# Kernel optimization log

Hardware: AMD Instinct MI355X
Metric: run time of the kernel (lower is better)

The kernel has to match this reference:

```python
"""Two layers of a hybrid causal decoder trunk with parallel head groups (Hymba-style).

Each layer (sandwich RMSNorm around every sub-layer, post-norm output added to the residual):
  h = h + 1/2 * postnorm(SwiGLU_1(prenorm(h)))                      # macaron half-step FFN
  z = prenorm(h) @ W_in  -> columns split among three mixers:
        A: stick-breaking attention, 6 heads x 128 (strictly causal, no positions)
        B: S5 diagonal complex SSM, 512 channels = 32 groups x 16, 64-dim complex state per group, GELU+GLU
        C: differential attention, 6 heads (q/k 2x64, v 128) + shared T5 relative bias
  h = h + postnorm(concat(A, B, C) @ W_out)
  h = h + 1/2 * postnorm(SwiGLU_2(prenorm(h)))                      # macaron half-step FFN

Input x: (BATCH, SEQ, D_MODEL) float32. Output: (BATCH, SEQ, D_MODEL).
"""
import math
import jax, jax.numpy as jnp
from jax import lax

D_MODEL = 2048
BATCH = 4
SEQ = 2048
DEPTH = 2

HEAD_DIM = 128
SB_HEADS = 6
SB_WIDTH = SB_HEADS * HEAD_DIM
SSM_CH_PER_GROUP = 16
SSM_GROUPS = 32
SSM_WIDTH = SSM_GROUPS * SSM_CH_PER_GROUP
SSM_STATE = 64
DIFF_HEADS = 6
DIFF_QK_DIM = HEAD_DIM // 2
DIFF_QK_WIDTH = DIFF_HEADS * 2 * DIFF_QK_DIM
DIFF_WIDTH = DIFF_HEADS * HEAD_DIM
MIX_WIDTH = SB_WIDTH + SSM_WIDTH + DIFF_WIDTH
IN_SPLIT_SIZES = (SB_WIDTH, SB_WIDTH, SB_WIDTH, SSM_WIDTH, DIFF_QK_WIDTH, DIFF_QK_WIDTH, DIFF_WIDTH)
IN_COLS = 3 * SB_WIDTH + SSM_WIDTH + 2 * DIFF_QK_WIDTH + DIFF_WIDTH
D_FF = 5632
FFN_RESIDUAL_WEIGHT = 0.5
NUM_BUCKETS = 32
MAX_DISTANCE = 128
Q_BLOCK = 128
NORM_EPS = 1e-6
DT_MIN = 1e-3
DT_MAX = 1e-1


def rms_norm(x, g):
    xf = x.astype(jnp.float32)
    y = xf * lax.rsqrt(jnp.mean(xf * xf, axis=-1, keepdims=True) + NORM_EPS)
    return (y * g.astype(jnp.float32)).astype(x.dtype)


def swiglu(x, w_gate, w_up, w_down):
    return (jax.nn.silu(x @ w_gate) * (x @ w_up)) @ w_down


def split_heads(t, n_heads, d):
    b, s, _ = t.shape
    return t.reshape(b, s, n_heads, d).transpose(0, 2, 1, 3)


def to_blocks(t):
    b, h, s, d = t.shape
    return jnp.moveaxis(t.reshape(b, h, s // Q_BLOCK, Q_BLOCK, d), 2, 0)


def from_blocks(t):
    nb, b, h, q, d = t.shape
    return jnp.transpose(t, (1, 0, 3, 2, 4)).reshape(b, nb * q, h * d)


def t5_bucket(q_pos, k_pos):
    n = jnp.maximum(q_pos[:, None] - k_pos[None, :], 0)
    max_exact = NUM_BUCKETS // 2
    nf = jnp.maximum(n, 1).astype(jnp.float32)
    large = max_exact + (jnp.log(nf / max_exact) / math.log(MAX_DISTANCE / max_exact)
                         * (NUM_BUCKETS - max_exact)).astype(jnp.int32)
    large = jnp.minimum(large, NUM_BUCKETS - 1)
    return jnp.where(n < max_exact, n, large)


def stick_breaking_attention(q, k, v):
    s = q.shape[2]
    scale = 1.0 / math.sqrt(HEAD_DIM)
    k_pos = jnp.arange(s, dtype=jnp.int32)

    def block(args):
        qb, q0 = args
        z = jnp.einsum('bhqd,bhkd->bhqk', qb, k, preferred_element_type=jnp.float32) * scale
        q_pos = q0 + jnp.arange(Q_BLOCK, dtype=jnp.int32)
        mask = k_pos[None, :] < q_pos[:, None]
        log_beta = jax.nn.log_sigmoid(z)
        log_keep = jnp.where(mask, jax.nn.log_sigmoid(-z), 0.0)
        between = lax.cumsum(log_keep, axis=3, reverse=True) - log_keep
        weights = jnp.where(mask, jnp.exp(log_beta + between), 0.0)
        return jnp.einsum('bhqk,bhkd->bhqd', weights.astype(v.dtype), v)

    starts = jnp.arange(s // Q_BLOCK, dtype=jnp.int32) * Q_BLOCK
    return from_blocks(lax.map(block, (to_blocks(q), starts)))


def diff_attention(q1, q2, k1, k2, v, lam, rel_bias):
    s = q1.shape[2]
    scale = 1.0 / math.sqrt(DIFF_QK_DIM)
    k_pos = jnp.arange(s, dtype=jnp.int32)
    neg = jnp.finfo(jnp.float32).min

    def block(args):
        q1b, q2b, q0 = args
        q_pos = q0 + jnp.arange(Q_BLOCK, dtype=jnp.int32)
        bias = jnp.transpose(rel_bias[t5_bucket(q_pos, k_pos)], (2, 0, 1)).astype(jnp.float32)
        mask = k_pos[None, :] <= q_pos[:, None]

        def probs(qb, kk):
            logits = jnp.einsum('bhqd,bhkd->bhqk', qb, kk, preferred_element_type=jnp.float32) * scale + bias
            return jax.nn.softmax(jnp.where(mask, logits, neg), axis=-1)

        p = probs(q1b, k1) - lam * probs(q2b, k2)
        return jnp.einsum('bhqk,bhkd->bhqd', p.astype(v.dtype), v)

    starts = jnp.arange(s // Q_BLOCK, dtype=jnp.int32) * Q_BLOCK
    return from_blocks(lax.map(block, (to_blocks(q1), to_blocks(q2), starts)))


def s5_mixer(u, a_re, a_im, log_dt, b_re, b_im, c_re, c_im, d_skip, w_glu, b_glu):
    bsz, s, _ = u.shape
    f32 = jnp.float32
    uf = u.astype(f32).reshape(bsz, s, SSM_GROUPS, SSM_CH_PER_GROUP)
    ar, ai = a_re.astype(f32), a_im.astype(f32)
    dt = jnp.exp(log_dt.astype(f32))[:, None]
    mag = jnp.exp(ar * dt)
    lb_re, lb_im = mag * jnp.cos(ai * dt), mag * jnp.sin(ai * dt)
    den = ar * ar + ai * ai
    f_re = ((lb_re - 1.0) * ar + lb_im * ai) / den
    f_im = (lb_im * ar - (lb_re - 1.0) * ai) / den
    br, bi = b_re.astype(f32), b_im.astype(f32)
    bb_re = f_re[..., None] * br - f_im[..., None] * bi
    bb_im = f_re[..., None] * bi + f_im[..., None] * br
    bu_re = jnp.einsum('gpc,bsgc->bsgp', bb_re, uf)
    bu_im = jnp.einsum('gpc,bsgc->bsgp', bb_im, uf)
    el_re = jnp.broadcast_to(lb_re, (1, s, SSM_GROUPS, SSM_STATE))
    el_im = jnp.broadcast_to(lb_im, (1, s, SSM_GROUPS, SSM_STATE))

    def combine(e1, e2):
        a1r, a1i, b1r, b1i = e1
        a2r, a2i, b2r, b2i = e2
        return (a2r * a1r - a2i * a1i, a2r * a1i + a2i * a1r,
                a2r * b1r - a2i * b1i + b2r, a2r * b1i + a2i * b1r + b2i)

    _, _, x_re, x_im = lax.associative_scan(combine, (el_re, el_im, bu_re, bu_im), axis=1)
    y = (jnp.einsum('gcp,bsgp->bsgc', c_re.astype(f32), x_re)
         - jnp.einsum('gcp,bsgp->bsgc', c_im.astype(f32), x_im)
         + d_skip.astype(f32) * uf)
    y = jax.nn.gelu(y.reshape(bsz, s, SSM_WIDTH)).astype(u.dtype)
    return y * jax.nn.sigmoid(y @ w_glu + b_glu)


def setup_inputs(seed: int = 0) -> dict:
    key = jax.random.key(seed)
    keys = iter(jax.random.split(key, 48))

    def nrm(shape, scale):
        return jax.random.normal(next(keys), shape, jnp.float32) * scale

    def gain(shape):
        return 1.0 + nrm(shape, 0.02)

    L, D, F = DEPTH, D_MODEL, D_FF
    G, P, C = SSM_GROUPS, SSM_STATE, SSM_CH_PER_GROUP
    n_idx = jnp.arange(P, dtype=jnp.float32)
    inp = {}
    inp["x"] = nrm((BATCH, SEQ, D), 1.0)
    inp["ffn1_pre_g"] = gain((L, D))
    inp["ffn1_w_gate"] = nrm((L, D, F), D ** -0.5)
    inp["ffn1_w_up"] = nrm((L, D, F), D ** -0.5)
    inp["ffn1_w_down"] = nrm((L, F, D), F ** -0.5)
    inp["ffn1_post_g"] = gain((L, D))
    inp["mix_pre_g"] = gain((L, D))
    inp["w_in"] = nrm((L, D, IN_COLS), D ** -0.5)
    inp["ssm_a_re"] = -0.5 + nrm((L, G, P), 0.01)
    inp["ssm_a_im"] = math.pi * n_idx + nrm((L, G, P), 0.01)
    inp["ssm_log_dt"] = jax.random.uniform(next(keys), (L, G), jnp.float32,
                                           math.log(DT_MIN), math.log(DT_MAX))
    inp["ssm_b_re"] = nrm((L, G, P, C), (2 * C) ** -0.5)
    inp["ssm_b_im"] = nrm((L, G, P, C), (2 * C) ** -0.5)
    inp["ssm_c_re"] = nrm((L, G, C, P), (2 * P) ** -0.5)
    inp["ssm_c_im"] = nrm((L, G, C, P), (2 * P) ** -0.5)
    inp["ssm_d"] = nrm((L, G, C), 1.0)
    inp["ssm_w_glu"] = nrm((L, SSM_WIDTH, SSM_WIDTH), SSM_WIDTH ** -0.5)
    inp["ssm_b_glu"] = nrm((L, SSM_WIDTH), 0.02)
    inp["diff_lq1"] = nrm((L, DIFF_QK_DIM), 0.1)
    inp["diff_lk1"] = nrm((L, DIFF_QK_DIM), 0.1)
    inp["diff_lq2"] = nrm((L, DIFF_QK_DIM), 0.1)
    inp["diff_lk2"] = nrm((L, DIFF_QK_DIM), 0.1)
    inp["diff_subln_g"] = gain((L, HEAD_DIM))
    inp["rel_bias"] = nrm((NUM_BUCKETS, DIFF_HEADS), 0.5)
    inp["w_out"] = nrm((L, MIX_WIDTH, D), MIX_WIDTH ** -0.5)
    inp["mix_post_g"] = gain((L, D))
    inp["ffn2_pre_g"] = gain((L, D))
    inp["ffn2_w_gate"] = nrm((L, D, F), D ** -0.5)
    inp["ffn2_w_up"] = nrm((L, D, F), D ** -0.5)
    inp["ffn2_w_down"] = nrm((L, F, D), F ** -0.5)
    inp["ffn2_post_g"] = gain((L, D))
    return inp


def reference(x, ffn1_pre_g, ffn1_w_gate, ffn1_w_up, ffn1_w_down, ffn1_post_g,
              mix_pre_g, w_in, ssm_a_re, ssm_a_im, ssm_log_dt, ssm_b_re, ssm_b_im,
              ssm_c_re, ssm_c_im, ssm_d, ssm_w_glu, ssm_b_glu,
              diff_lq1, diff_lk1, diff_lq2, diff_lk2, diff_subln_g, rel_bias,
              w_out, mix_post_g,
              ffn2_pre_g, ffn2_w_gate, ffn2_w_up, ffn2_w_down, ffn2_post_g):
    split_points = [sum(IN_SPLIT_SIZES[:i + 1]) for i in range(len(IN_SPLIT_SIZES) - 1)]
    h = x
    for l in range(DEPTH):
        y = swiglu(rms_norm(h, ffn1_pre_g[l]), ffn1_w_gate[l], ffn1_w_up[l], ffn1_w_down[l])
        h = h + FFN_RESIDUAL_WEIGHT * rms_norm(y, ffn1_post_g[l])

        xn = rms_norm(h, mix_pre_g[l])
        proj = xn @ w_in[l]
        sb_q, sb_k, sb_v, ssm_u, dq, dk, dv = jnp.split(proj, split_points, axis=-1)
        b, s, _ = proj.shape

        o_sb = stick_breaking_attention(split_heads(sb_q, SB_HEADS, HEAD_DIM),
                                        split_heads(sb_k, SB_HEADS, HEAD_DIM),
                                        split_heads(sb_v, SB_HEADS, HEAD_DIM))

        o_ssm = s5_mixer(ssm_u, ssm_a_re[l], ssm_a_im[l], ssm_log_dt[l], ssm_b_re[l], ssm_b_im[l],
                         ssm_c_re[l], ssm_c_im[l], ssm_d[l], ssm_w_glu[l], ssm_b_glu[l])

        qh = dq.reshape(b, s, DIFF_HEADS, 2, DIFF_QK_DIM).transpose(3, 0, 2, 1, 4)
        kh = dk.reshape(b, s, DIFF_HEADS, 2, DIFF_QK_DIM).transpose(3, 0, 2, 1, 4)
        vh = split_heads(dv, DIFF_HEADS, HEAD_DIM)
        lambda_init = 0.8 - 0.6 * math.exp(-0.3 * l)
        lam = (jnp.exp(jnp.sum(diff_lq1[l].astype(jnp.float32) * diff_lk1[l].astype(jnp.float32)))
               - jnp.exp(jnp.sum(diff_lq2[l].astype(jnp.float32) * diff_lk2[l].astype(jnp.float32)))
               + lambda_init)
        o_diff = diff_attention(qh[0], qh[1], kh[0], kh[1], vh, lam, rel_bias)
        o_diff = rms_norm(o_diff.reshape(b, s, DIFF_HEADS, HEAD_DIM), diff_subln_g[l]) * (1.0 - lambda_init)
        o_diff = o_diff.reshape(b, s, DIFF_WIDTH)

        mixed = jnp.concatenate([o_sb, o_ssm, o_diff], axis=-1)
        h = h + rms_norm(mixed @ w_out[l], mix_post_g[l])

        y = swiglu(rms_norm(h, ffn2_pre_g[l]), ffn2_w_gate[l], ffn2_w_up[l], ffn2_w_down[l])
        h = h + FFN_RESIDUAL_WEIGHT * rms_norm(y, ffn2_post_g[l])
    return h
```

## Files before the change

### kernel.hip

```cpp
#include <hip/hip_runtime.h>
#include <cstdio>
#include <cstdint>
namespace pg8 {
#define PG8_LAS __attribute__((address_space(3)))
typedef unsigned short bf16_t;
typedef short bf16x8 __attribute__((ext_vector_type(8)));
typedef float f32x4 __attribute__((ext_vector_type(4)));
typedef unsigned u32x4 __attribute__((ext_vector_type(4)));
constexpr int BM = 256, BK = 64, HALF = 128, HTB = HALF * BK * 2  , STAGE_BYTES = 8 * HTB, NXCD = 8, WGM = 8;

__host__ __device__ __forceinline__ int lds_byte(int r, int c) { const int st = (r >> 4) * 2 + (c >> 5), rr = r & 15, cc = c & 31, ob = rr * 64 + cc * 2; return st * 1024 + (ob ^ (((ob >> 9) & 1) << 5)); }
__host__ __device__ __forceinline__ void stage_rc(int b, int& R, int& C) { const int st = b / 1024, sb = b % 1024, swz = sb ^ (((sb >> 9) & 1) << 5); R = (st >> 1) * 16 + swz / 64; C = (st & 1) * 32 + (swz % 64) / 2; }
__host__ __device__ __forceinline__ int perm32(int rho) { const int n = rho >> 4, i = rho & 15; return 8 * (i >> 2) + 4 * n + (i & 3); }

struct Unit { int pm, pn; };
struct Gemm { const bf16_t* A; const bf16_t* Bt; int M, N, K; };

struct StaticOrder {
    int nM, nN, nwg, G, c;
    __host__ __device__ void init(int M, int N, int G_, int c_) { nM = M / BM; nN = N / BM; nwg = nM * nN; G = G_; c = c_; }
    __host__ __device__ bool next(int i, Unit& u) const {
        const long L = (long)i * G + c; if (L >= nwg) return false;
        int wgid = (int)L; { const int q = nwg / NXCD, r = nwg % NXCD, xcd = wgid % NXCD, off = wgid / NXCD; wgid = (xcd < r ? xcd * (q + 1) : r * (q + 1) + (xcd - r) * q) + off; }
        const int nig = WGM * nN, gid = wgid / nig, fm = gid * WGM, gsz = (nM - fm) < WGM ? (nM - fm) : WGM;
// ... 485 lines not shown
                for (int s = 0; s < 8; ++s) { const bf16x8 kf = *(const LAS bf16x8*)(kp + 32 * s); c = MFMA32(kf, qf[s], c); }
                const int keyb = k0 + 32 * kh + 4 * h;
                float lk[16], lb[16], gs[4], og[4];
#pragma unroll
                for (int i = 0; i < 16; ++i) { const int key = keyb + (i & 3) + 8 * (i >> 2); const float z = c[i] * SCALE;
                    const float e = __expf(-fabsf(z)); const float ls = fminf(z, 0.f) - __logf(1.0f + e);
                    lb[i] = ls; lk[i] = (key < q) ? (ls - z) : 0.f; }
#pragma unroll
                for (int g = 0; g < 4; ++g) { gs[g] = (lk[4 * g] + lk[4 * g + 1]) + (lk[4 * g + 2] + lk[4 * g + 3]); og[g] = __shfl_xor(gs[g], 32); }
                const float sg = (gs[0] + gs[1]) + (gs[2] + gs[3]), so = (og[0] + og[1]) + (og[2] + og[3]);
                float after[4];
                after[3] = (h ? 0.f : og[3]);
                after[2] = gs[3] + og[3] + (h ? 0.f : og[2]);
                after[1] = gs[3] + gs[2] + og[3] + og[2] + (h ? 0.f : og[1]);
                after[0] = gs[3] + gs[2] + gs[1] + og[3] + og[2] + og[1] + (h ? 0.f : og[0]);
                float wv[16];
#pragma unroll
                for (int g = 0; g < 4; ++g) { const float base = R + after[g];
                    const float s3 = 0.f, s2 = lk[4 * g + 3], s1 = s2 + lk[4 * g + 2], s0 = s1 + lk[4 * g + 1];
                    const float bt[4] = {s0, s1, s2, s3};
#pragma unroll
                    for (int j = 0; j < 4; ++j) { const int i = 4 * g + j; const int key = keyb + j + 8 * g;
                        wv[i] = (key < q) ? __expf(lb[i] + base + bt[j]) : 0.f; } }
                R += sg + so;
                u32x4 p0, p1;
                p0.x = cvtpk(wv[0], wv[1]); p0.y = cvtpk(wv[2], wv[3]); p0.z = cvtpk(wv[4], wv[5]); p0.w = cvtpk(wv[6], wv[7]);
                p1.x = cvtpk(wv[8], wv[9]); p1.y = cvtpk(wv[10], wv[11]); p1.z = cvtpk(wv[12], wv[13]); p1.w = cvtpk(wv[14], wv[15]);
                pv_half(o, Vb, kh, __builtin_bit_cast(bf16x8, p0), __builtin_bit_cast(bf16x8, p1), lane);
            }
            wdone = __all(R < -110.f);
        }
        if (lane == 0) flags[(it & 1) * 8 + w] = wdone ? 1 : 0;
    }
    bf16* Og = MIX + (rowb + q) * DM + MIX_SB + hd * 128 + 4 * h;
#pragma unroll
    for (int db = 0; db < 4; ++db)
#pragma unroll
        for (int g = 0; g < 4; ++g) { u32x2 ov; ov.x = cvtpk(o[db][4 * g], o[db][4 * g + 1]); ov.y = cvtpk(o[db][4 * g + 2], o[db][4 * g + 3]); *(u32x2*)(Og + 32 * db + 8 * g) = ov; }
    __syncthreads();
}

__device__ __forceinline__ f32x16 diff_qk(const LAS char* kp, const LAS char* qp) {
    f32x16 c;
#pragma unroll
    for (int i = 0; i < 16; ++i) c[i] = 0.f;
#pragma unroll
    for (int s = 0; s < 4; ++s) { const bf16x8 kf = *(const LAS bf16x8*)(kp + 32 * s); const bf16x8 qf = *(const LAS bf16x8*)(qp + 32 * s); c = MFMA32(kf, qf, c); }
    return c;
}
__device__ __forceinline__ void diff_sm(f32x16& c, bool far, float bfar, const LAS float* bt, int q, int keyb, float& m, float& l, f32x16 (&o)[4], bf16x8& P0, bf16x8& P1) {
    const float SC2 = 0.125f * LOG2E;
    if (far) {
#pragma unroll
        for (int i = 0; i < 16; ++i) c[i] = c[i] * SC2 + bfar;
    } else {
#pragma unroll
        for (int i = 0; i < 16; ++i) { const int key = keyb + (i & 3) + 8 * (i >> 2); const int n = q - key; const int ni = n < 0 ? 0 : (n > 128 ? 128 : n);
            c[i] = (n < 0) ? -INFINITY : (c[i] * SC2 + bt[ni]); }
    }
    float mx = fmaxf(fmaxf(c[0], c[1]), fmaxf(c[2], c[3]));
#pragma unroll
    for (int i = 4; i < 16; i += 4) mx = fmaxf(mx, fmaxf(fmaxf(c[i], c[i + 1]), fmaxf(c[i + 2], c[i + 3])));
    mx = fmaxf(mx, __shfl_xor(mx, 32));
    const float mnew = fmaxf(m, mx);
    if (__any(mx > m + 8.0f)) {
        const float sc = __builtin_amdgcn_exp2f(m - mnew); l *= sc;
#pragma unroll
        for (int d = 0; d < 4; ++d)
#pragma unroll
            for (int i = 0; i < 16; ++i) o[d][i] *= sc;
        m = mnew;
    }
    float a = 0.f;
#pragma unroll
    for (int i = 0; i < 16; ++i) { c[i] = __builtin_amdgcn_exp2f(c[i] - m); a += c[i]; }
    l += a;
    u32x4 p0, p1;
    p0.x = cvtpk(c[0], c[1]); p0.y = cvtpk(c[2], c[3]); p0.z = cvtpk(c[4], c[5]); p0.w = cvtpk(c[6], c[7]);
    p1.x = cvtpk(c[8], c[9]); p1.y = cvtpk(c[10], c[11]); p1.z = cvtpk(c[12], c[13]); p1.w = cvtpk(c[14], c[15]);
    P0 = __builtin_bit_cast(bf16x8, p0); P1 = __builtin_bit_cast(bf16x8, p1);
}
__device__ __forceinline__ void diff_unit(LAS char* lds, const bf16* PROJ, bf16* MIX, const float* relb, float lam, float outscale, const float* subg, int b, int hd, int qb) {
    int tid_o = threadIdx.x; asm volatile("" : "+v"(tid_o)); const int tid = tid_o, lane = tid & 63, r = lane & 31, h = lane >> 5, w = __builtin_amdgcn_readfirstlane(tid >> 6);
    const int rg = w & 3, kh = w >> 2;
    const int q0 = qb * 128, qw = q0 + 32 * rg, q = qw + r;
    const size_t rowb = (size_t)b * SEQ;
    LAS float* bt = (LAS float*)(lds + A_BIAS);
    if (tid < 129) { const int bucket = tid < 128 ? (int)T5B[tid] : 31; bt[tid] = relb[bucket * 6 + hd] * LOG2E; }
    LAS char* qp = lds + A_Q + w * (32 * KP) + r * KP + 16 * h;
    { const bf16* Qg = PROJ + (rowb + q) * INC + C_DQ + hd * 128 + 8 * h;
#pragma unroll
      for (int s = 0; s < 8; ++s) *(LAS u32x4*)(qp + 32 * s) = *(const u32x4*)(Qg + 16 * s); }
    const bf16* Kg = PROJ + rowb * INC + C_DK + hd * 128; const bf16* Vg = PROJ + rowb * INC + C_DV + hd * 128;
    float m1 = -1e30f, m2 = -1e30f, l1 = 0.f, l2 = 0.f;
    f32x16 o1[4], o2[4];
#pragma unroll
    for (int d = 0; d < 4; ++d)
#pragma unroll
        for (int i = 0; i < 16; ++i) { o1[d][i] = 0.f; o2[d][i] = 0.f; }
    const int nt = ((q0 + 127) >> 6) + 1;
    u32x4 kr[2], vr[2];
    tile_prefetch(kr, Kg, tid); tile_prefetch(vr, Vg, tid);
#pragma unroll 1
    for (int kt = 0; kt < nt; ++kt) {
        const int buf = kt & 1;
        LAS char* Kb = lds + A_K + buf * KBYTES; LAS char* Vb = lds + A_V + buf * VBYTES;
        tile_store(Kb, KP, kr, tid); tile_store(Vb, VP, vr, tid);
        __syncthreads();
        if (kt + 1 < nt) { tile_prefetch(kr, Kg + (size_t)((kt + 1) * 64) * INC, tid); tile_prefetch(vr, Vg + (size_t)((kt + 1) * 64) * INC, tid); }
        const int k0 = kt * 64;
        if (k0 + 32 * kh <= qw + 31) {
            const bool far = (qw - (k0 + 63)) >= 128; const float bfar = bt[128];
            const LAS char* kp = Kb + (32 * kh + r) * KP + 16 * h;
            const int keyb = k0 + 32 * kh + 4 * h;
            bf16x8 Pa, Pb, Pc, Pd;
            f32x16 c1 = diff_qk(kp, qp), c2 = diff_qk(kp + 128, qp + 128);
            diff_sm(c1, far, bfar, bt, q, keyb, m1, l1, o1, Pa, Pb);
            pv_half(o1, Vb, kh, Pa, Pb, lane);
            diff_sm(c2, far, bfar, bt, q, keyb, m2, l2, o2, Pc, Pd);
            pv_half(o2, Vb, kh, Pc, Pd, lane);
            __builtin_amdgcn_sched_barrier(0);
        }
    }
    l1 += __shfl_xor(l1, 32); l2 += __shfl_xor(l2, 32);
    __syncthreads();
    LAS float* EX = (LAS float*)(lds + rg * 16384) + lane;
    LAS float* ST = (LAS float*)(lds + 65536 + rg * 1024) + lane;
    if (kh == 1) { ST[0] = m1; ST[64] = l1; ST[128] = m2; ST[192] = l2;
#pragma unroll
        for (int d = 0; d < 4; ++d)
#pragma unroll
            for (int i = 0; i < 16; ++i) EX[(16 * d + i) * 64] = o1[d][i]; }
    __syncthreads();
    float f2a = 1.f, f2b = 0.f;
    if (kh == 0) {
        const float mb1 = ST[0], lb1 = ST[64], mb2 = ST[128], lb2 = ST[192];
        const float mn1 = fmaxf(m1, mb1), fa = __builtin_amdgcn_exp2f(m1 - mn1), fb = __builtin_amdgcn_exp2f(mb1 - mn1);
        l1 = l1 * fa + lb1 * fb;
#pragma unroll
        for (int d = 0; d < 4; ++d)
#pragma unroll
            for (int i = 0; i < 16; ++i) o1[d][i] = o1[d][i] * fa + EX[(16 * d + i) * 64] * fb;
        const float mn2 = fmaxf(m2, mb2); f2a = __builtin_amdgcn_exp2f(m2 - mn2); f2b = __builtin_amdgcn_exp2f(mb2 - mn2);
        l2 = l2 * f2a + lb2 * f2b;
    }
    __syncthreads();
    if (kh == 1) {
#pragma unroll
        for (int d = 0; d < 4; ++d)
#pragma unroll
            for (int i = 0; i < 16; ++i) EX[(16 * d + i) * 64] = o2[d][i]; }
    __syncthreads();
    if (kh == 0) {
        const float inv1 = 1.0f / l1, inv2 = lam / l2;
        float ss = 0.f;
#pragma unroll
        for (int db = 0; db < 4; ++db)
#pragma unroll
            for (int i = 0; i < 16; ++i) { const float v2 = o2[db][i] * f2a + EX[(16 * db + i) * 64] * f2b; const float v = o1[db][i] * inv1 - v2 * inv2; o1[db][i] = v; ss += v * v; }
        ss += __shfl_xor(ss, 32);
        const float rs = outscale / sqrtf(ss * (1.0f / 128.0f) + EPS);
        bf16* Og = MIX + (rowb + q) * DM + MIX_DIFF + hd * 128 + 4 * h;
#pragma unroll
        for (int db = 0; db < 4; ++db)
#pragma unroll
            for (int g = 0; g < 4; ++g) { const f32x4 gg = *(const f32x4*)(subg + 32 * db + 8 * g + 4 * h);
                u32x2 ov; ov.x = cvtpk(o1[db][4 * g] * rs * gg.x, o1[db][4 * g + 1] * rs * gg.y); ov.y = cvtpk(o1[db][4 * g + 2] * rs * gg.z, o1[db][4 * g + 3] * rs * gg.w); *(u32x2*)(Og + 32 * db + 8 * g) = ov; }
    }
    __syncthreads();
}

constexpr int S_E = 0, S_XT = 16384, S_XTB = 32 * KP;
__device__ __forceinline__ float gelu_tanh(float y) {
    const float a = 0.7978845608028654f * (y + 0.044715f * y * y * y);
    const float t = 1.0f - 2.0f / (__expf(2.0f * a) + 1.0f);
    return 0.5f * y * (1.0f + t);
}
#define SSM_BU(uf_) \
    f32x16 a_re, b_re, a_im, b_im; \
    { f32x16 z; _Pragma("unroll") for (int i = 0; i < 16; ++i) z[i] = 0.f; \
      a_re = MFMA32(uf_, bfrag[0], z); b_re = MFMA32(uf_, bfrag[1], z); a_im = MFMA32(uf_, bfrag[2], z); b_im = MFMA32(uf_, bfrag[3], z); \
      _Pragma("unroll") for (int i = 0; i < 16; ++i) { \
          auto s1 = __builtin_amdgcn_permlane32_swap(__float_as_uint(a_re[i]), __float_as_uint(b_re[i]), false, false); a_re[i] = __uint_as_float(s1[0]); b_re[i] = __uint_as_float(s1[1]); \
          auto s2 = __builtin_amdgcn_permlane32_swap(__float_as_uint(a_im[i]), __float_as_uint(b_im[i]), false, false); a_im[i] = __uint_as_float(s2[0]); b_im[i] = __uint_as_float(s2[1]); } }
#define SSM_ADV(bur_, bui_) do { const float nxr = lr * xr - li * xi + (bur_), nxi = lr * xi + li * xr + (bui_); xr = nxr; xi = nxi; } while (0)
__device__ __forceinline__ void ssm_unit(LAS char* lds, int l, const bf16* PROJ, bf16* YSB, int b, int g, unsigned* done_cnt) {
    int tid_o = threadIdx.x; asm volatile("" : "+v"(tid_o)); const int tid = tid_o, lane = tid & 63, r = lane & 31, h = lane >> 5, w = __builtin_amdgcn_readfirstlane(tid >> 6);
    const int lg = l * 32 + g;
    const size_t rowb = (size_t)b * SEQ;
    LAS float* E = (LAS float*)(lds + S_E);
    LAS char* XT = lds + S_XT + w * S_XTB;
    const int trow = 16 * ((r >> 2) & 1) + (r & 3) + 4 * (r >> 3);
    const float ar = IN(8)[lg * 64 + lane], ai = IN(9)[lg * 64 + lane], dt = expf(IN(10)[lg]);
    const float mag = expf(ar * dt); const float lr = mag * cosf(ai * dt), li = mag * sinf(ai * dt);
    const float den = ar * ar + ai * ai;
    const float fr = ((lr - 1.0f) * ar + li * ai) / den, fi = (li * ar - (lr - 1.0f) * ai) / den;
    bf16x8 bfrag[4];
    { float bbr[16], bbi[16], pbr[16], pbi[16];
      const f32x4* br4 = (const f32x4*)(IN(11) + ((size_t)lg * 64 + lane) * 16); const f32x4* bi4 = (const f32x4*)(IN(12) + ((size_t)lg * 64 + lane) * 16);
#pragma unroll
      for (int j = 0; j < 4; ++j) { const f32x4 br = br4[j], bi = bi4[j];
#pragma unroll
          for (int e = 0; e < 4; ++e) { bbr[4 * j + e] = fr * br[e] - fi * bi[e]; bbi[4 * j + e] = fr * bi[e] + fi * br[e]; } }
#pragma unroll
      for (int c = 0; c < 16; ++c) { pbr[c] = __shfl_xor(bbr[c], 32); pbi[c] = __shfl_xor(bbi[c], 32); }
#pragma unroll
      for (int nb = 0; nb < 4; ++nb) { const bool own = ((nb & 1) == h); float v[8];
#pragma unroll
          for (int j = 0; j < 8; ++j) { const float o_ = (nb < 2) ? (h ? bbr[8 + j] : bbr[j]) : (h ? bbi[8 + j] : bbi[j]); const float p_ = (nb < 2) ? (h ? pbr[8 + j] : pbr[j]) : (h ? pbi[8 + j] : pbi[j]); v[j] = own ? o_ : p_; }
          u32x4 pk; pk.x = cvtpk(v[0], v[1]); pk.y = cvtpk(v[2], v[3]); pk.z = cvtpk(v[4], v[5]); pk.w = cvtpk(v[6], v[7]); bfrag[nb] = __builtin_bit_cast(bf16x8, pk); } }
    bf16x8 cmf[9];
#pragma unroll
    for (int s = 0; s < 8; ++s) { u32x4 pk = {0u, 0u, 0u, 0u};
        if (r < 16) { const float* src = (s < 4 ? IN(13) : IN(14)) + ((size_t)lg * 16 + r) * 64 + 16 * (s & 3) + 8 * h; const float sg = s < 4 ? 1.0f : -1.0f;
            const f32x4 a = *(const f32x4*)src * sg, c = *(const f32x4*)(src + 4) * sg;
            pk.x = cvtpk(a.x, a.y); pk.y = cvtpk(a.z, a.w); pk.z = cvtpk(c.x, c.y); pk.w = cvtpk(c.z, c.w); }
        cmf[s] = __builtin_bit_cast(bf16x8, pk); }
    { const float dsk = IN(15)[lg * 16 + (r & 15)]; float v[8];
#pragma unroll
      for (int j = 0; j < 8; ++j) v[j] = (r < 16 && (8 * h + j) == r) ? dsk : 0.f;
      u32x4 pk; pk.x = cvtpk(v[0], v[1]); pk.y = cvtpk(v[2], v[3]); pk.z = cvtpk(v[4], v[5]); pk.w = cvtpk(v[6], v[7]); cmf[8] = __builtin_bit_cast(bf16x8, pk); }
    float l64r = lr, l64i = li;
#pragma unroll
    for (int s = 0; s < 6; ++s) { const float nr = l64r * l64r - l64i * l64i, ni = 2.0f * l64r * l64i; l64r = nr; l64i = ni; }
#define SSM_UADDR(bi_) (PROJ + (rowb + 64 * (w + 8 * ((bi_) >> 1)) + 32 * ((bi_) & 1) + trow) * INC + C_U + g * 16 + 8 * h)
    {
        bf16x8 ufc = *(const bf16x8*)SSM_UADDR(0);
        float xr = 0.f, xi = 0.f;
#pragma unroll 1
        for (int bi = 0; bi < 8; ++bi) {
            const bf16x8 ufn = *(const bf16x8*)SSM_UADDR(bi < 7 ? bi + 1 : 7);
            SSM_BU(ufc)
#pragma unroll
            for (int i = 0; i < 16; ++i) SSM_ADV(a_re[i], a_im[i]);
#pragma unroll
            for (int i = 0; i < 16; ++i) SSM_ADV(b_re[i], b_im[i]);
            if (bi & 1) { const int k = w + 8 * (bi >> 1); E[k * 128 + lane] = xr; E[k * 128 + 64 + lane] = xi; xr = 0.f; xi = 0.f; }
            ufc = ufn;
        }
    }
    __syncthreads();
    LAS char* xw = XT + 2 * lane;
    const LAS char* xrd = XT + r * KP + 16 * h;
    {
        float cr = 0.f, ci = 0.f;
#pragma unroll 1
        for (int k = 0; k < w; ++k) { const float er = E[k * 128 + lane], ei = E[k * 128 + 64 + lane]; const float nr = l64r * cr - l64i * ci + er, ni = l64r * ci + l64i * cr + ei; cr = nr; ci = ni; }
        bf16x8 ufc = *(const bf16x8*)SSM_UADDR(0);
        float xr = cr, xi = ci;
#pragma unroll 1
// ... 76 lines not shown
constexpr int CV_P0_END = 2 * I_G;
constexpr int CV_A_END = 4 * I_G + I_D + I_IN + I_OUT + I_GLU - 2 * I_G + 2048;
constexpr int CV_B_END = CV_PER_LAYER;
constexpr int CV_M_END = CV_PER_LAYER + 2 * I_G + I_D + I_IN + I_OUT + I_GLU;
constexpr int CV_MB = (CV_M_END - CV_B_END) / 64;
#endif
static_assert((CV_M_END - CV_B_END) % 64 == 0, "mixer-phase conversion batches");
#ifndef PHASE_MASK
#define PHASE_MASK 0xFFFF
#endif
#define PH(k) if constexpr (((PHASE_MASK) >> (k)) & 1)
#ifndef MK_SYNC
#define MK_SYNC() do { XcdBarrier xb_; xb_.bar = (unsigned*)ws + 1024; xb_.x = xb_xcc_id(); xb_.st = (volatile LAS unsigned*)(lds + LDS_BYTES - 32); xcd_barrier(xb_); } while (0)
#endif
#ifndef CV_P0_LIM
#define CV_P0_LIM (2 * I_G)
#endif
#ifndef CV_LIM_GU1
#define CV_LIM_GU1 32000
#endif
#ifndef CV_LIM_WIN
#define CV_LIM_WIN 52000
#endif
#ifndef CV_LIM_MIX
#define CV_LIM_MIX 64000
#endif
__global__ void __launch_bounds__(NTHREADS, 2) fwd_megakernel(Args args) {
    extern __shared__ __attribute__((aligned(16))) unsigned char lds_raw[];
    cg::grid_group grid = cg::this_grid();
    LAS unsigned char* lds = (LAS unsigned char*)lds_raw;
    const int G = gridDim.x, bid = blockIdx.x, ngw = G * NWAVES;
    if (threadIdx.x < 2) ((volatile LAS unsigned*)(lds + LDS_BYTES - 32))[threadIdx.x] = 0u;
    __syncthreads();
    (void)xcd_barrier_post((unsigned*)(kargs_ptr()->ws) + 1024, (volatile LAS unsigned*)(lds + LDS_BYTES - 32));
#define LANE_SETUP() int tid_o = threadIdx.x; asm volatile("" : "+v"(tid_o)); const int lane = tid_o & 63, wave = __builtin_amdgcn_readfirstlane(tid_o >> 6), gw = bid * NWAVES + wave; (void)gw; (void)lane
#define ws (kargs_ptr()->ws)
#define XN ((bf16*)(ws + WS_XN))
#define BIG ((bf16*)(ws + WS_BIG))
#define Y ((bf16*)(ws + WS_Y))
#define MIX ((bf16*)(ws + WS_MIX))
#define YS ((float*)(ws + WS_YS))
#define YSB ((bf16*)(ws + WS_YSB))
#define H (kargs_ptr()->out)

    { convert_static(0, CV_P0_END, 0, G, ws, lds);
      PH(0) { LANE_SETUP();
        row_pass(nullptr, IN(0), nullptr, XN, nullptr, 0.f, IN(1), gw, ngw, lane); }
    }
    if (__builtin_expect(kargs_ptr()->out == nullptr, 0)) grid.sync();
    MK_SYNC();

#pragma unroll 1
    for (int l = 0; l < NLAYER; ++l) {
#define lw (ws + WS_W + (size_t)l * LW_SIZE)
#pragma unroll 1
        for (int f = 0; f < 2; ++f) {
            PH(1) { pg8::Gemm g{XN, (const bf16*)(lw + (f ? LW_GU2 : LW_GU1)), M, 2 * FF, DM}; pg8::StaticOrder S; S.init(M, 2 * FF, G, bid);
              pg8::EpiSwiGLU E{BIG, FF};
              pg8::gemm_phase<pg8::EpiSwiGLU, pg8::StaticOrder, true, true>(lds, g, S, E); }
            MK_SYNC();
            PH(2) { pg8::Gemm g{BIG, (const bf16*)(lw + (f ? LW_D2 : LW_D1)), M, DM, FF}; pg8::StaticOrder S; S.init(M, DM, G, bid);
              pg8::EpiBf16Plain E{Y, DM};
              pg8::gemm_phase<pg8::EpiBf16Plain, pg8::StaticOrder, true, true>(lds, g, S, E); }
            MK_SYNC();
            PH(3) { LANE_SETUP(); const float* gpost = (f ? IN(30) : IN(5)) + (size_t)l * DM;
              const float* gpre = f == 0 ? IN(6) + (size_t)l * DM : (l + 1 < NLAYER ? IN(1) + (size_t)(l + 1) * DM : nullptr);
              row_pass(Y, (l == 0 && f == 0) ? IN(0) : (const float*)H, H, XN, gpost, 0.5f, gpre, gw, ngw, lane); }
            if (f == 1) break;
            MK_SYNC();
            PH(4) { pg8::Gemm g{XN, (const bf16*)(lw + LW_IN), M, INC, DM}; pg8::StaticOrder S; S.init(M, INC, G, bid);
              pg8::EpiBf16Plain E{BIG, INC};
              pg8::gemm_phase<pg8::EpiBf16Plain, pg8::StaticOrder, true, true>(lds, g, S, E); }
            MK_SYNC();
#ifndef MIX_REPS
#define MIX_REPS 1
#endif
            {
                LANE_SETUP();
                const float lambda_init = 0.8f - 0.6f * expf(-0.3f * (float)l);
                const float d1 = wave_sum(IN(18)[l * 64 + lane] * IN(19)[l * 64 + lane]);
                const float d2 = wave_sum(IN(20)[l * 64 + lane] * IN(21)[l * 64 + lane]);
                const float lam = expf(d1) - expf(d2) + lambda_init;
                volatile LAS int* slot = (volatile LAS int*)(lds + LDS_BYTES - 64);
                const unsigned myx = xb_xcc_id() & 7u;
#pragma unroll 1
                for (unsigned xo = 0; xo < 8; ++xo) {
                    const int x = (int)((myx + xo) & 7u);
                    unsigned* ctr = (unsigned*)ws + 64 * (l * 8 + x);
                    for (;;) {
                        if (tid_o == 0) *slot = (int)atomicAdd(ctr, 1u);
                        __syncthreads();
                        const int item = *slot;
                        __syncthreads();
                        if (item >= 64) break;
                        if (item < 24 || item >= 40) { PH(5) { const int di = item < 24 ? item : item - 16; const int qb = 15 - (di / 3), bh = 8 * (di % 3) + x;
                            diff_unit((LAS char*)lds, BIG, MIX, IN(23), lam, 1.0f - lambda_init, IN(22) + (size_t)l * 128, bh / 6, bh % 6, qb); } }
                        else { PH(6) { const int u = 8 * (item - 24) + x; ssm_unit((LAS char*)lds, l, BIG, YSB, u / 32, u % 32, (unsigned*)ws + 6144 + 64 * (l * 4 + u / 32)); } }
                    }
                }
            }
            PH(8) { int tid_o = threadIdx.x; asm volatile("" : "+v"(tid_o));
                volatile LAS int* slot = (volatile LAS int*)(lds + LDS_BYTES - 64);
                unsigned* ctr = (unsigned*)ws + 5632 + 64 * l;
                for (;;) {
                    if (tid_o == 0) *slot = (int)atomicAdd(ctr, 1u);
                    __syncthreads();
                    const int item = *slot;
                    __syncthreads();
                    if (item >= 64) break;
                    pg8::Gemm g{YSB, (const bf16*)(lw + LW_GLU), M, 512, 512};
                    pg8::GatedUnit S1{pg8::Unit{item >> 1, item & 1}, (unsigned*)ws + 6144 + 64 * (l * 4 + (item >> 4)), 32u};
                    pg8::EpiGlu E{MIX + MIX_SSM, DM, YSB, 512, IN(17) + (size_t)l * 512};
                    pg8::gemm_phase<pg8::EpiGlu, pg8::GatedUnit, true, true>(lds, g, S1, E);
                    __syncthreads();
                }
            }
            PH(7) { int tid_o = threadIdx.x; asm volatile("" : "+v"(tid_o));
                volatile LAS int* slot = (volatile LAS int*)(lds + LDS_BYTES - 64);
                const unsigned myx = xb_xcc_id() & 7u;
#pragma unroll 1
                for (unsigned xo = 0; xo < 8; ++xo) {
                    const int x = (int)((myx + xo) & 7u);
                    unsigned* ctr = (unsigned*)ws + 4608 + 64 * (l * 8 + x);
                    for (;;) {
                        if (tid_o == 0) *slot = (int)atomicAdd(ctr, 1u);
                        __syncthreads();
                        const int item = *slot;
                        __syncthreads();
                        if (item >= 24) break;
                        const int qb = 7 - (item / 3), bh = 8 * (item % 3) + x; sb_unit((LAS char*)lds, BIG, MIX, bh / 6, bh % 6, qb);
                    }
                }
            }
            MK_SYNC();
            PH(9) { pg8::Gemm g{MIX, (const bf16*)(lw + LW_OUT), M, DM, DM}; pg8::StaticOrder S; S.init(M, DM, G, bid);
              pg8::EpiBf16Plain E{Y, DM};
              pg8::gemm_phase<pg8::EpiBf16Plain, pg8::StaticOrder, true, true>(lds, g, S, E); }
            MK_SYNC();
            PH(3) { LANE_SETUP(); row_pass(Y, H, H, XN, IN(25) + (size_t)l * DM, 1.0f, IN(26) + (size_t)l * DM, gw, ngw, lane); }
            MK_SYNC();
        }
        if (l + 1 < NLAYER) MK_SYNC();
    }
}

#undef ws
#undef XN
#undef BIG
#undef Y
#undef MIX
#undef YS
#undef YSB
#undef H
#undef lw
extern "C" void kernel_launch(void* const* d_in, const int* in_sizes, int n_in, void* d_out, int out_size, void* d_ws, size_t ws_size, hipStream_t stream) {
    static int grid = 0;
    if (grid == 0) {
        if (n_in != 31 || out_size != M * DM || ws_size < WS_END) { fprintf(stderr, "kernel_launch: unexpected shapes (n_in %d, out %d, ws %zu < %zu)\n", n_in, out_size, ws_size, (size_t)WS_END); grid = -1; return; }
        int dev = 0, cus = 0, per_cu = 0;
        hipGetDevice(&dev); hipDeviceGetAttribute(&cus, hipDeviceAttributeMultiprocessorCount, dev);
        if (hipFuncSetAttribute((const void*)fwd_megakernel, hipFuncAttributeMaxDynamicSharedMemorySize, LDS_BYTES) != hipSuccess) { fprintf(stderr, "kernel_launch: hipFuncSetAttribute failed\n"); grid = -1; return; }
        hipOccupancyMaxActiveBlocksPerMultiprocessor(&per_cu, (const void*)fwd_megakernel, NTHREADS, LDS_BYTES);
        if (per_cu < 1) { fprintf(stderr, "kernel_launch: occupancy query says %d blocks per CU\n", per_cu); per_cu = 1; }
        (void)hipGetLastError();
        grid = cus * 1;
    }
    if (grid < 0) return;
    if (hipMemsetAsync(d_ws, 0, 65536, stream) != hipSuccess) { fprintf(stderr, "kernel_launch: memset failed\n"); return; }
    Args a{};
    for (int i = 0; i < 31; ++i) a.in[i] = (const float*)d_in[i];
    a.out = (float*)d_out; a.ws = (unsigned char*)d_ws;
    void* kargs[] = {&a};
    hipError_t e = hipLaunchCooperativeKernel((const void*)fwd_megakernel, dim3(grid), dim3(NTHREADS), kargs, LDS_BYTES, stream);
    if (e != hipSuccess) fprintf(stderr, "kernel_launch: cooperative launch failed: %s (grid %d)\n", hipGetErrorString(e), grid);
}
```

Measured before the change: 3.116 ms.

## Split differential attention by softmax map across waves; prefetch two tiles; reorder phases

```diff
diff --git a/kernel.hip b/kernel.hip
--- a/kernel.hip
+++ b/kernel.hip
@@ -591,82 +591,64 @@
 }
 __device__ __forceinline__ void diff_unit(LAS char* lds, const bf16* PROJ, bf16* MIX, const float* relb, float lam, float outscale, const float* subg, int b, int hd, int qb) {
     int tid_o = threadIdx.x; asm volatile("" : "+v"(tid_o)); const int tid = tid_o, lane = tid & 63, r = lane & 31, h = lane >> 5, w = __builtin_amdgcn_readfirstlane(tid >> 6);
-    const int rg = w & 3, kh = w >> 2;
+    const int rg = w & 3, mp = w >> 2;
     const int q0 = qb * 128, qw = q0 + 32 * rg, q = qw + r;
     const size_t rowb = (size_t)b * SEQ;
     LAS float* bt = (LAS float*)(lds + A_BIAS);
     if (tid < 129) { const int bucket = tid < 128 ? (int)T5B[tid] : 31; bt[tid] = relb[bucket * 6 + hd] * LOG2E; }
     LAS char* qp = lds + A_Q + w * (32 * KP) + r * KP + 16 * h;
-    { const bf16* Qg = PROJ + (rowb + q) * INC + C_DQ + hd * 128 + 8 * h;
-#pragma unroll
-      for (int s = 0; s < 8; ++s) *(LAS u32x4*)(qp + 32 * s) = *(const u32x4*)(Qg + 16 * s); }
+    { const bf16* Qg = PROJ + (rowb + q) * INC + C_DQ + hd * 128 + 64 * mp + 8 * h;
+#pragma unroll
+      for (int s = 0; s < 4; ++s) *(LAS u32x4*)(qp + 32 * s) = *(const u32x4*)(Qg + 16 * s); }
     const bf16* Kg = PROJ + rowb * INC + C_DK + hd * 128; const bf16* Vg = PROJ + rowb * INC + C_DV + hd * 128;
-    float m1 = -1e30f, m2 = -1e30f, l1 = 0.f, l2 = 0.f;
-    f32x16 o1[4], o2[4];
+    float m = -1e30f, l = 0.f;
+    f32x16 o[4];
 #pragma unroll
     for (int d = 0; d < 4; ++d)
 #pragma unroll
-        for (int i = 0; i < 16; ++i) { o1[d][i] = 0.f; o2[d][i] = 0.f; }
+        for (int i = 0; i < 16; ++i) o[d][i] = 0.f;
     const int nt = ((q0 + 127) >> 6) + 1;
-    u32x4 kr[2], vr[2];
-    tile_prefetch(kr, Kg, tid); tile_prefetch(vr, Vg, tid);
-#pragma unroll 1
-    for (int kt = 0; kt < nt; ++kt) {
-        const int buf = kt & 1;
-        LAS char* Kb = lds + A_K + buf * KBYTES; LAS char* Vb = lds + A_V + buf * VBYTES;
-        tile_store(Kb, KP, kr, tid); tile_store(Vb, VP, vr, tid);
-        __syncthreads();
-        if (kt + 1 < nt) { tile_prefetch(kr, Kg + (size_t)((kt + 1) * 64) * INC, tid); tile_prefetch(vr, Vg + (size_t)((kt + 1) * 64) * INC, tid); }
-        const int k0 = kt * 64;
-        if (k0 + 32 * kh <= qw + 31) {
-            const bool far = (qw - (k0 + 63)) >= 128; const float bfar = bt[128];
-            const LAS char* kp = Kb + (32 * kh + r) * KP + 16 * h;
-            const int keyb = k0 + 32 * kh + 4 * h;
-            bf16x8 Pa, Pb, Pc, Pd;
-            f32x16 c1 = diff_qk(kp, qp), c2 = diff_qk(kp + 128, qp + 128);
-            diff_sm(c1, far, bfar, bt, q, keyb, m1, l1, o1, Pa, Pb);
-            pv_half(o1, Vb, kh, Pa, Pb, lane);
-            diff_sm(c2, far, bfar, bt, q, keyb, m2, l2, o2, Pc, Pd);
-            pv_half(o2, Vb, kh, Pc, Pd, lane);
-            __builtin_amdgcn_sched_barrier(0);
-        }
-    }
-    l1 += __shfl_xor(l1, 32); l2 += __shfl_xor(l2, 32);
+    u32x4 krA[2], vrA[2], krB[2], vrB[2];
+    tile_prefetch(krA, Kg, tid); tile_prefetch(vrA, Vg, tid);
+    tile_prefetch(krB, Kg + (size_t)64 * INC, tid); tile_prefetch(vrB, Vg + (size_t)64 * INC, tid);
+#define DIFF_TILE(kt_, KR, VR) do { \
+        const int buf = (kt_) & 1; \
+        LAS char* Kb = lds + A_K + buf * KBYTES; LAS char* Vb = lds + A_V + buf * VBYTES; \
+        tile_store(Kb, KP, KR, tid); tile_store(Vb, VP, VR, tid); \
+        __syncthreads(); \
+        if ((kt_) + 2 < nt) { tile_prefetch(KR, Kg + (size_t)(((kt_) + 2) * 64) * INC, tid); tile_prefetch(VR, Vg + (size_t)(((kt_) + 2) * 64) * INC, tid); } \
+        const int k0 = (kt_) * 64; \
+        if (k0 <= qw + 31) { \
+            const bool far = (qw - (k0 + 63)) >= 128; const float bfar = bt[128]; \
+            const bool two = (k0 + 32 <= qw + 31); \
+            const LAS char* kp = Kb + r * KP + 16 * h + 128 * mp; \
+            bf16x8 Pa, Pb, Pc, Pd; \
+            f32x16 c0 = diff_qk(kp, qp), c1; \
+            if (two) c1 = diff_qk(kp + 32 * KP, qp); \
+            diff_sm(c0, far, bfar, bt, q, k0 + 4 * h, m, l, o, Pa, Pb); \
+            pv_half(o, Vb, 0, Pa, Pb, lane); \
+            if (two) { diff_sm(c1, far, bfar, bt, q, k0 + 32 + 4 * h, m, l, o, Pc, Pd); pv_half(o, Vb, 1, Pc, Pd, lane); } \
+            __builtin_amdgcn_sched_barrier(0); \
+        } } while (0)
+#pragma unroll 1
+    for (int kt = 0; kt < nt; kt += 2) { DIFF_TILE(kt, krA, vrA); DIFF_TILE(kt + 1, krB, vrB); }
+#undef DIFF_TILE
+    l += __shfl_xor(l, 32);
+    const float inv = (mp ? lam : 1.0f) / l;
     __syncthreads();
     LAS float* EX = (LAS float*)(lds + rg * 16384) + lane;
-    LAS float* ST = (LAS float*)(lds + 65536 + rg * 1024) + lane;
-    if (kh == 1) { ST[0] = m1; ST[64] = l1; ST[128] = m2; ST[192] = l2;
+    if (mp == 1) {
 #pragma unroll
         for (int d = 0; d < 4; ++d)
 #pragma unroll
-            for (int i = 0; i < 16; ++i) EX[(16 * d + i) * 64] = o1[d][i]; }
+            for (int i = 0; i < 16; ++i) EX[(16 * d + i) * 64] = o[d][i] * inv; }
     __syncthreads();
-    float f2a = 1.f, f2b = 0.f;
-    if (kh == 0) {
-        const float mb1 = ST[0], lb1 = ST[64], mb2 = ST[128], lb2 = ST[192];
-        const float mn1 = fmaxf(m1, mb1), fa = __builtin_amdgcn_exp2f(m1 - mn1), fb = __builtin_amdgcn_exp2f(mb1 - mn1);
-        l1 = l1 * fa + lb1 * fb;
-#pragma unroll
-        for (int d = 0; d < 4; ++d)
-#pragma unroll
-            for (int i = 0; i < 16; ++i) o1[d][i] = o1[d][i] * fa + EX[(16 * d + i) * 64] * fb;
-        const float mn2 = fmaxf(m2, mb2); f2a = __builtin_amdgcn_exp2f(m2 - mn2); f2b = __builtin_amdgcn_exp2f(mb2 - mn2);
-        l2 = l2 * f2a + lb2 * f2b;
-    }
-    __syncthreads();
-    if (kh == 1) {
-#pragma unroll
-        for (int d = 0; d < 4; ++d)
-#pragma unroll
-            for (int i = 0; i < 16; ++i) EX[(16 * d + i) * 64] = o2[d][i]; }
-    __syncthreads();
-    if (kh == 0) {
-        const float inv1 = 1.0f / l1, inv2 = lam / l2;
+    if (mp == 0) {
         float ss = 0.f;
 #pragma unroll
         for (int db = 0; db < 4; ++db)
 #pragma unroll
-            for (int i = 0; i < 16; ++i) { const float v2 = o2[db][i] * f2a + EX[(16 * db + i) * 64] * f2b; const float v = o1[db][i] * inv1 - v2 * inv2; o1[db][i] = v; ss += v * v; }
+            for (int i = 0; i < 16; ++i) { const float v = o[db][i] * inv - EX[(16 * db + i) * 64]; o[db][i] = v; ss += v * v; }
         ss += __shfl_xor(ss, 32);
         const float rs = outscale / sqrtf(ss * (1.0f / 128.0f) + EPS);
         bf16* Og = MIX + (rowb + q) * DM + MIX_DIFF + hd * 128 + 4 * h;
@@ -674,7 +656,7 @@
         for (int db = 0; db < 4; ++db)
 #pragma unroll
             for (int g = 0; g < 4; ++g) { const f32x4 gg = *(const f32x4*)(subg + 32 * db + 8 * g + 4 * h);
-                u32x2 ov; ov.x = cvtpk(o1[db][4 * g] * rs * gg.x, o1[db][4 * g + 1] * rs * gg.y); ov.y = cvtpk(o1[db][4 * g + 2] * rs * gg.z, o1[db][4 * g + 3] * rs * gg.w); *(u32x2*)(Og + 32 * db + 8 * g) = ov; }
+                u32x2 ov; ov.x = cvtpk(o[db][4 * g] * rs * gg.x, o[db][4 * g + 1] * rs * gg.y); ov.y = cvtpk(o[db][4 * g + 2] * rs * gg.z, o[db][4 * g + 3] * rs * gg.w); *(u32x2*)(Og + 32 * db + 8 * g) = ov; }
     }
     __syncthreads();
 }
@@ -934,6 +916,23 @@
                     }
                 }
             }
+            PH(7) { int tid_o = threadIdx.x; asm volatile("" : "+v"(tid_o));
+                volatile LAS int* slot = (volatile LAS int*)(lds + LDS_BYTES - 64);
+                const unsigned myx = xb_xcc_id() & 7u;
+#pragma unroll 1
+                for (unsigned xo = 0; xo < 8; ++xo) {
+                    const int x = (int)((myx + xo) & 7u);
+                    unsigned* ctr = (unsigned*)ws + 4608 + 64 * (l * 8 + x);
+                    for (;;) {
+                        if (tid_o == 0) *slot = (int)atomicAdd(ctr, 1u);
+                        __syncthreads();
+                        const int item = *slot;
+                        __syncthreads();
+                        if (item >= 24) break;
+                        const int qb = 7 - (item / 3), bh = 8 * (item % 3) + x; sb_unit((LAS char*)lds, BIG, MIX, bh / 6, bh % 6, qb);
+                    }
+                }
+            }
             PH(8) { int tid_o = threadIdx.x; asm volatile("" : "+v"(tid_o));
                 volatile LAS int* slot = (volatile LAS int*)(lds + LDS_BYTES - 64);
                 unsigned* ctr = (unsigned*)ws + 5632 + 64 * l;
@@ -948,23 +947,6 @@
                     pg8::EpiGlu E{MIX + MIX_SSM, DM, YSB, 512, IN(17) + (size_t)l * 512};
                     pg8::gemm_phase<pg8::EpiGlu, pg8::GatedUnit, true, true>(lds, g, S1, E);
                     __syncthreads();
-                }
-            }
-            PH(7) { int tid_o = threadIdx.x; asm volatile("" : "+v"(tid_o));
-                volatile LAS int* slot = (volatile LAS int*)(lds + LDS_BYTES - 64);
-                const unsigned myx = xb_xcc_id() & 7u;
-#pragma unroll 1
-                for (unsigned xo = 0; xo < 8; ++xo) {
-                    const int x = (int)((myx + xo) & 7u);
-                    unsigned* ctr = (unsigned*)ws + 4608 + 64 * (l * 8 + x);
-                    for (;;) {
-                        if (tid_o == 0) *slot = (int)atomicAdd(ctr, 1u);
-                        __syncthreads();
-                        const int item = *slot;
-                        __syncthreads();
-                        if (item >= 24) break;
-                        const int qb = 7 - (item / 3), bh = 8 * (item % 3) + x; sb_unit((LAS char*)lds, BIG, MIX, bh / 6, bh % 6, qb);
-                    }
                 }
             }
             MK_SYNC();
```

Result: no change. 3.094 ms (-0.7%).

## Unify mixer work queues and peek per-XCD counters before stealing

Applied to the files above, without the earlier changes.

```diff
diff --git a/kernel.hip b/kernel.hip
--- a/kernel.hip
+++ b/kernel.hip
@@ -917,53 +917,48 @@
                 const float d2 = wave_sum(IN(20)[l * 64 + lane] * IN(21)[l * 64 + lane]);
                 const float lam = expf(d1) - expf(d2) + lambda_init;
                 volatile LAS int* slot = (volatile LAS int*)(lds + LDS_BYTES - 64);
-                const unsigned myx = xb_xcc_id() & 7u;
+                volatile LAS int* peekv = (volatile LAS int*)(lds + LDS_BYTES - 128);
+                const int myx = (int)(xb_xcc_id() & 7u);
 #pragma unroll 1
-                for (unsigned xo = 0; xo < 8; ++xo) {
-                    const int x = (int)((myx + xo) & 7u);
-                    unsigned* ctr = (unsigned*)ws + 64 * (l * 8 + x);
-                    for (;;) {
+                for (int stage = 0; stage < 3; ++stage) {
+                    const int limit = stage == 0 ? 64 : (stage == 1 ? 24 : 64);
+                    const int cbase = stage == 0 ? 64 * (l * 8) : (stage == 1 ? 4608 + 64 * (l * 8) : 5632 + 64 * l);
+#pragma unroll 1
+                    for (int pass = 0; ; ++pass) {
+                        int x = 0;
+                        if (stage == 2) { if (pass) break; }
+                        else if (pass == 0) x = myx;
+                        else {
+                            if (tid_o < 8) peekv[tid_o] = (int)__hip_atomic_load((unsigned*)ws + cbase + 64 * tid_o, __ATOMIC_RELAXED, __HIP_MEMORY_SCOPE_AGENT);
+                            __syncthreads();
+                            x = -1;
+#pragma unroll
+                            for (int j = 7; j >= 0; --j) { const int xx = (myx + j) & 7; if (peekv[xx] < limit) x = xx; }
+                            __syncthreads();
+                            if (x < 0) break;
+                        }
+                        unsigned* ctr = (unsigned*)ws + cbase + 64 * x;
                         if (tid_o == 0) *slot = (int)atomicAdd(ctr, 1u);
                         __syncthreads();
-                        const int item = *slot;
+                        int item = *slot;
                         __syncthreads();
-                        if (item >= 64) break;
-                        if (item < 24 || item >= 40) { PH(5) { const int di = item < 24 ? item : item - 16; const int qb = 15 - (di / 3), bh = 8 * (di % 3) + x;
-                            diff_unit((LAS char*)lds, BIG, MIX, IN(23), lam, 1.0f - lambda_init, IN(22) + (size_t)l * 128, bh / 6, bh % 6, qb); } }
-                        else { PH(6) { const int u = 8 * (item - 24) + x; ssm_unit((LAS char*)lds, l, BIG, YSB, u / 32, u % 32, (unsigned*)ws + 6144 + 64 * (l * 4 + u / 32)); } }
-                    }
-                }
-            }
-            PH(8) { int tid_o = threadIdx.x; asm volatile("" : "+v"(tid_o));
-                volatile LAS int* slot = (volatile LAS int*)(lds + LDS_BYTES - 64);
-                unsigned* ctr = (unsigned*)ws + 5632 + 64 * l;
-                for (;;) {
-                    if (tid_o == 0) *slot = (int)atomicAdd(ctr, 1u);
-                    __syncthreads();
-                    const int item = *slot;
-                    __syncthreads();
-                    if (item >= 64) break;
-                    pg8::Gemm g{YSB, (const bf16*)(lw + LW_GLU), M, 512, 512};
-                    pg8::GatedUnit S1{pg8::Unit{item >> 1, item & 1}, (unsigned*)ws + 6144 + 64 * (l * 4 + (item >> 4)), 32u};
-                    pg8::EpiGlu E{MIX + MIX_SSM, DM, YSB, 512, IN(17) + (size_t)l * 512};
-                    pg8::gemm_phase<pg8::EpiGlu, pg8::GatedUnit, true, true>(lds, g, S1, E);
-                    __syncthreads();
-                }
-            }
-            PH(7) { int tid_o = threadIdx.x; asm volatile("" : "+v"(tid_o));
-                volatile LAS int* slot = (volatile LAS int*)(lds + LDS_BYTES - 64);
-                const unsigned myx = xb_xcc_id() & 7u;
-#pragma unroll 1
-                for (unsigned xo = 0; xo < 8; ++xo) {
-                    const int x = (int)((myx + xo) & 7u);
-                    unsigned* ctr = (unsigned*)ws + 4608 + 64 * (l * 8 + x);
-                    for (;;) {
-                        if (tid_o == 0) *slot = (int)atomicAdd(ctr, 1u);
-                        __syncthreads();
-                        const int item = *slot;
-                        __syncthreads();
-                        if (item >= 24) break;
-                        const int qb = 7 - (item / 3), bh = 8 * (item % 3) + x; sb_unit((LAS char*)lds, BIG, MIX, bh / 6, bh % 6, qb);
+                        while (item < limit) {
+                            if (stage == 0) {
+                                if (item < 24 || item >= 40) { PH(5) { const int di = item < 24 ? item : item - 16; const int qb = 15 - (di / 3), bh = 8 * (di % 3) + x;
+                                    diff_unit((LAS char*)lds, BIG, MIX, IN(23), lam, 1.0f - lambda_init, IN(22) + (size_t)l * 128, bh / 6, bh % 6, qb); } }
+                                else { PH(6) { const int u = 8 * (item - 24) + x; ssm_unit((LAS char*)lds, l, BIG, YSB, u / 32, u % 32, (unsigned*)ws + 6144 + 64 * (l * 4 + u / 32)); } }
+                            } else if (stage == 1) { PH(7) { const int qb = 7 - (item / 3), bh = 8 * (item % 3) + x; sb_unit((LAS char*)lds, BIG, MIX, bh / 6, bh % 6, qb); } }
+                            else { PH(8) {
+                                pg8::Gemm g{YSB, (const bf16*)(lw + LW_GLU), M, 512, 512};
+                                pg8::GatedUnit S1{pg8::Unit{item >> 1, item & 1}, (unsigned*)ws + 6144 + 64 * (l * 4 + (item >> 4)), 32u};
+                                pg8::EpiGlu E{MIX + MIX_SSM, DM, YSB, 512, IN(17) + (size_t)l * 512};
+                                pg8::gemm_phase<pg8::EpiGlu, pg8::GatedUnit, true, true>(lds, g, S1, E);
+                                __syncthreads(); } }
+                            if (tid_o == 0) *slot = (int)atomicAdd(ctr, 1u);
+                            __syncthreads();
+                            item = *slot;
+                            __syncthreads();
+                        }
                     }
                 }
             }
```

Measured after the change: 3.095 ms, median of 2. About the same (-0.7%).
